# Optimization experiments

Hardware: AMD Instinct MI355X
Metric: run time of the kernel (lower is better)

## Reference

```python
"""Hybrid decoder layer: one sandwich-normalised mixer sub-layer with three parallel branches
(causal multi-scale pooling mixer, chunked gated DeltaNet, 4-head cross-attention into 256
memory tokens). Each branch is Mamba-style widened with a SiLU gate path, projected to D_MODEL,
merged by per-channel sigmoid gates computed from the normalised input, then one output projection.

Inputs:  x (BATCH, SEQ, D_MODEL), mem (BATCH, MEM_LEN, D_MODEL), per-layer parameters stacked on a
leading DEPTH axis.
Output:  (BATCH, SEQ, D_MODEL).
"""
import math
import jax, jax.numpy as jnp
from jax import lax
import numpy as np

D_MODEL = 1024
BATCH = 8
SEQ = 2048
DEPTH = 1

HEAD_DIM = 128
DN_HEADS = D_MODEL // HEAD_DIM
DN_WIDTH = DN_HEADS * HEAD_DIM
POOL_WINDOWS = (2, 4, 8, 16)
POOL_GROUPS = len(POOL_WINDOWS)
POOL_WIDTH = D_MODEL // 2
POOL_GROUP_DIM = POOL_WIDTH // POOL_GROUPS
MEM_LEN = 256
MEM_HEADS = 4
MEM_WIDTH = D_MODEL // 2
MEM_HEAD_DIM = MEM_WIDTH // MEM_HEADS
CONV_WIDTH = 4
CHUNK = 64
N_BRANCH = 3
EPS = 1e-6

IN_SPLITS = (POOL_WIDTH, POOL_WIDTH, DN_WIDTH, DN_WIDTH, DN_WIDTH, DN_HEADS, DN_HEADS,
             DN_WIDTH, MEM_WIDTH, MEM_WIDTH, N_BRANCH * D_MODEL)
IN_WIDTH = int(sum(IN_SPLITS))
IN_OFFSETS = [int(o) for o in np.cumsum(IN_SPLITS)[:-1]]


def rms_norm(x, w):
    xf = x.astype(jnp.float32)
    y = xf * lax.rsqrt(jnp.mean(xf * xf, axis=-1, keepdims=True) + EPS)
    return (y * w.astype(jnp.float32)).astype(x.dtype)


def l2norm(x):
    return x * lax.rsqrt(jnp.sum(x * x, axis=-1, keepdims=True) + EPS)


def pool_mixer(u, mix_w, scale):
    """Causal multi-scale pooling: per group, trailing-window mean minus token, group linear, scale.
    u (B,S,POOL_WIDTH); mix_w (G,GD,GD); scale (POOL_WIDTH,)."""
    B, S, _ = u.shape
    uf = u.astype(jnp.float32)
    c = jnp.cumsum(uf, axis=1)
    t = jnp.arange(1, S + 1, dtype=jnp.float32)[None, :, None]
    outs = []
    for g, w in enumerate(POOL_WINDOWS):
        sl = slice(g * POOL_GROUP_DIM, (g + 1) * POOL_GROUP_DIM)
        cg = c[..., sl]
        prev = jnp.pad(cg, ((0, 0), (w, 0), (0, 0)))[:, :S]
        mean = (cg - prev) / jnp.minimum(t, float(w))
        outs.append(mean - uf[..., sl])
    p = jnp.stack(outs, axis=2).astype(u.dtype)
    m = jnp.einsum('bsgc,gcd->bsgd', p, mix_w).reshape(B, S, POOL_WIDTH)
    return m * scale


def causal_dwconv(x, w):
    """Depthwise causal conv. x (B,S,C), w (K,C)."""
    K, C = w.shape
    return lax.conv_general_dilated(x, w[:, None, :].astype(x.dtype), window_strides=(1,),
                                    padding=[(K - 1, 0)],
                                    dimension_numbers=('NWC', 'WIO', 'NWC'),
                                    feature_group_count=C)


def gated_delta_rule(q, k, v, g, beta):
    """Chunked gated delta rule: S_t = a_t (I - b_t k_t k_t^T) S_{t-1} + b_t k_t v_t^T, o_t = S_t^T q_t.
    q,k,v (B,S,H,D) f32; g (log decay <= 0), beta (B,S,H) f32. Returns (B,S,H,Dv) f32."""
    B, S, H, Dk = q.shape
    Dv = v.shape[-1]
    N = S // CHUNK

    def chunks(t):
        return t.reshape(B, N, CHUNK, H, -1).transpose(0, 3, 1, 2, 4)

    q = chunks(l2norm(q) * (Dk ** -0.5))
    k = chunks(l2norm(k))
    v = chunks(v)
    g = g.reshape(B, N, CHUNK, H).transpose(0, 3, 1, 2)
    beta = beta.reshape(B, N, CHUNK, H).transpose(0, 3, 1, 2)
    gc = jnp.cumsum(g, axis=-1)

    tril = jnp.tril(jnp.ones((CHUNK, CHUNK), dtype=bool))
    stril = jnp.tril(jnp.ones((CHUNK, CHUNK), dtype=bool), k=-1)
    diff = gc[..., :, None] - gc[..., None, :]
    decay = jnp.where(tril, jnp.exp(jnp.where(tril, diff, 0.0)), 0.0)

    kb = k * beta[..., None]
    A = jnp.where(stril, jnp.einsum('bhnid,bhnjd->bhnij', kb, k) * decay, 0.0)
    eye = jnp.eye(CHUNK, dtype=A.dtype)
    T = lax.linalg.triangular_solve(eye + A, jnp.broadcast_to(eye, A.shape),
                                    left_side=True, lower=True, unit_diagonal=True)
    u = jnp.einsum('bhnij,bhnjd->bhnid', T, v * beta[..., None])
    w = jnp.einsum('bhnij,bhnjd->bhnid', T, kb * jnp.exp(gc)[..., None])
    a_qk = jnp.where(tril, jnp.einsum('bhnid,bhnjd->bhnij', q, k) * decay, 0.0)
    qg = q * jnp.exp(gc)[..., None]
    kd = k * jnp.exp(gc[..., -1:] - gc)[..., None]
    glast = jnp.exp(gc[..., -1])

    xs = tuple(jnp.moveaxis(t, 2, 0) for t in (u, w, a_qk, qg, kd, glast))

    def step(state, inp):
        u_n, w_n, a_n, qg_n, kd_n, gl_n = inp
        v_new = u_n - jnp.einsum('bhck,bhkv->bhcv', w_n, state)
        o = jnp.einsum('bhck,bhkv->bhcv', qg_n, state) + jnp.einsum('bhcj,bhjv->bhcv', a_n, v_new)
        state = state * gl_n[..., None, None] + jnp.einsum('bhck,bhcv->bhkv', kd_n, v_new)
        return state, o

    s0 = jnp.zeros((B, H, Dk, Dv), dtype=jnp.float32)
    _, o = lax.scan(step, s0, xs)
    return o.transpose(1, 0, 3, 2, 4).reshape(B, S, H, Dv)


def memory_attention(qm, mem_n, w_kv):
    """4-head cross-attention from sequence queries into memory tokens. qm (B,S,MEM_WIDTH)."""
    B, S, _ = qm.shape
    kv = mem_n @ w_kv
    km, vm = jnp.split(kv, 2, axis=-1)
    q = qm.reshape(B, S, MEM_HEADS, MEM_HEAD_DIM)
    km = km.reshape(B, -1, MEM_HEADS, MEM_HEAD_DIM)
    vm = vm.reshape(B, -1, MEM_HEADS, MEM_HEAD_DIM)
    s = jnp.einsum('bshd,bmhd->bhsm', q, km).astype(jnp.float32) * (MEM_HEAD_DIM ** -0.5)
    p = jax.nn.softmax(s, axis=-1).astype(vm.dtype)
    return jnp.einsum('bhsm,bmhd->bshd', p, vm).reshape(B, S, MEM_WIDTH)


def hybrid_layer(x, mem, pre_norm_w, mem_norm_w, w_in, conv_w, a_log, dt_bias, dn_norm_w,
                 pool_mix_w, pool_scale, w_mem_kv, w_proj_pool, w_proj_delta, w_proj_mem,
                 w_out, post_norm_w):
    B, S, D = x.shape
    h = rms_norm(x, pre_norm_w)
    proj = h @ w_in
    (xa, za, qd, kd, vd, a_raw, b_raw, zd, qm, zm, gate_raw) = jnp.split(proj, IN_OFFSETS, axis=-1)

    ya = pool_mixer(xa, pool_mix_w, pool_scale) * jax.nn.silu(za)

    qkv = jax.nn.silu(causal_dwconv(jnp.concatenate([qd, kd, vd], axis=-1), conv_w))
    qd, kd, vd = jnp.split(qkv, 3, axis=-1)
    shp = (B, S, DN_HEADS, HEAD_DIM)
    g = -jnp.exp(a_log.astype(jnp.float32)) * jax.nn.softplus(
        a_raw.astype(jnp.float32) + dt_bias.astype(jnp.float32))
    beta = jax.nn.sigmoid(b_raw.astype(jnp.float32))
    o = gated_delta_rule(qd.reshape(shp).astype(jnp.float32), kd.reshape(shp).astype(jnp.float32),
                         vd.reshape(shp).astype(jnp.float32), g, beta)
    yb = rms_norm(o, dn_norm_w).reshape(B, S, DN_WIDTH).astype(x.dtype) * jax.nn.silu(zd)

    yc = memory_attention(qm, rms_norm(mem, mem_norm_w), w_mem_kv) * jax.nn.silu(zm)

    gates = jax.nn.sigmoid(gate_raw).reshape(B, S, N_BRANCH, D)
    y = (gates[:, :, 0] * (ya @ w_proj_pool)
         + gates[:, :, 1] * (yb @ w_proj_delta)
         + gates[:, :, 2] * (yc @ w_proj_mem))
    out = y @ w_out
    return x + rms_norm(out, post_norm_w)


def setup_inputs(seed: int = 0) -> dict:
    key = jax.random.key(seed)
    ks = jax.random.split(key, 20)
    L, D = DEPTH, D_MODEL
    f32 = jnp.float32

    def nrm(k, shape, fan_in):
        return jax.random.normal(k, shape, f32) * (fan_in ** -0.5)

    dt = jnp.exp(jax.random.uniform(ks[8], (L, DN_HEADS), f32, math.log(1e-3), math.log(1e-1)))
    return {
        "x": jax.random.normal(ks[0], (BATCH, SEQ, D), f32),
        "mem": jax.random.normal(ks[1], (BATCH, MEM_LEN, D), f32),
        "pre_norm_w": 1.0 + 0.05 * jax.random.normal(ks[2], (L, D), f32),
        "mem_norm_w": 1.0 + 0.05 * jax.random.normal(ks[3], (L, D), f32),
        "w_in": nrm(ks[4], (L, D, IN_WIDTH), D),
        "conv_w": nrm(ks[5], (L, CONV_WIDTH, 3 * DN_WIDTH), CONV_WIDTH),
        "a_log": jnp.log(jax.random.uniform(ks[6], (L, DN_HEADS), f32, 1.0, 16.0)),
        "dt_bias": dt + jnp.log(-jnp.expm1(-dt)),
        "dn_norm_w": 1.0 + 0.05 * jax.random.normal(ks[7], (L, HEAD_DIM), f32),
        "pool_mix_w": nrm(ks[9], (L, POOL_GROUPS, POOL_GROUP_DIM, POOL_GROUP_DIM), POOL_GROUP_DIM),
        "pool_scale": 1.0 + 0.1 * jax.random.normal(ks[10], (L, POOL_WIDTH), f32),
        "w_mem_kv": nrm(ks[11], (L, D, 2 * MEM_WIDTH), D),
        "w_proj_pool": nrm(ks[12], (L, POOL_WIDTH, D), POOL_WIDTH),
        "w_proj_delta": nrm(ks[13], (L, DN_WIDTH, D), DN_WIDTH),
        "w_proj_mem": nrm(ks[14], (L, MEM_WIDTH, D), MEM_WIDTH),
        "w_out": nrm(ks[15], (L, D, D), D),
        "post_norm_w": 1.0 + 0.05 * jax.random.normal(ks[16], (L, D), f32),
    }


def reference(x, mem, pre_norm_w, mem_norm_w, w_in, conv_w, a_log, dt_bias, dn_norm_w,
              pool_mix_w, pool_scale, w_mem_kv, w_proj_pool, w_proj_delta, w_proj_mem,
              w_out, post_norm_w):
    for l in range(DEPTH):
        x = hybrid_layer(x, mem, pre_norm_w[l], mem_norm_w[l], w_in[l], conv_w[l], a_log[l],
                         dt_bias[l], dn_norm_w[l], pool_mix_w[l], pool_scale[l], w_mem_kv[l],
                         w_proj_pool[l], w_proj_delta[l], w_proj_mem[l], w_out[l], post_norm_w[l])
    return x
```

## Files before the change

kernel.hip:

```cpp
#include <hip/hip_runtime.h>
#include <hip/hip_cooperative_groups.h>
#include <cstdio>
#include <cstdint>
namespace cg = cooperative_groups;

#ifndef MK_PER_PHASE
#define MK_PER_PHASE 0
#endif

#define LAS __attribute__((address_space(3)))
typedef unsigned short bf16_t;
typedef short bf16x8 __attribute__((ext_vector_type(8)));
typedef float f32x4 __attribute__((ext_vector_type(4)));
typedef unsigned u32x4 __attribute__((ext_vector_type(4)));
typedef unsigned u32x2 __attribute__((ext_vector_type(2)));

constexpr int DM = 1024, NB = 8, SEQ = 2048, M = NB * SEQ, INW = 9232, MEML = 256;
constexpr float EPS = 1e-6f;
constexpr size_t MiB = 1u << 20;
constexpr size_t WS_WT = 0;
constexpr size_t WS_WKV = 18 * MiB;
constexpr size_t WS_WP = 20 * MiB;
constexpr size_t WS_WD = 21 * MiB;
constexpr size_t WS_WM = 23 * MiB;
// ... 352 lines not shown
            asm volatile("s_waitcnt vmcnt(0)" ::: "memory");
            const unsigned og = xb_add(&bar[XB_TOP], 1u);
            const unsigned tg = og / nx;
            if (og + 1u == (tg + 1u) * nx) xb_add(&bar[XB_TOPGEN], 1u);
            else XB_SPIN(xb_ld(&bar[XB_TOPGEN]) == tg, bar);
            __builtin_amdgcn_fence(__ATOMIC_ACQUIRE, "agent");
            xb_add(&bar[XB_XGEN(b.x)], 1u);
            asm volatile("s_waitcnt vmcnt(0)" ::: "memory");
        } else {
            XB_SPIN(xb_ld(&bar[XB_XGEN(b.x)]) == gen, bar);
            __builtin_amdgcn_fence(__ATOMIC_ACQUIRE, "agent");
            asm volatile("s_waitcnt vmcnt(0)" ::: "memory");
        }
    }
    __syncthreads();
}


struct Args {
    const float *x, *mem, *pre_w, *mem_w, *w_in, *conv_w, *a_log, *dt_bias, *dn_w, *mix_w, *pool_scale, *w_kv, *w_pp, *w_pd, *w_pm, *w_out, *post_w;
    float* out; unsigned char* ws; int ph_lo, ph_hi;
};

__device__ __forceinline__ float wave_sum(float v) {
    v += __builtin_bit_cast(float, __builtin_amdgcn_update_dpp(0, __builtin_bit_cast(int, v), 0xB1, 0xF, 0xF, false));
    v += __builtin_bit_cast(float, __builtin_amdgcn_update_dpp(0, __builtin_bit_cast(int, v), 0x4E, 0xF, 0xF, false));
    v += __builtin_bit_cast(float, __builtin_amdgcn_update_dpp(0, __builtin_bit_cast(int, v), 0x124, 0xF, 0xF, false));
    v += __builtin_bit_cast(float, __builtin_amdgcn_update_dpp(0, __builtin_bit_cast(int, v), 0x128, 0xF, 0xF, false));
    const int vi = __builtin_bit_cast(int, v);
    const float s0 = __builtin_bit_cast(float, __builtin_amdgcn_readlane(vi, 0)), s1 = __builtin_bit_cast(float, __builtin_amdgcn_readlane(vi, 16));
    const float s2 = __builtin_bit_cast(float, __builtin_amdgcn_readlane(vi, 32)), s3 = __builtin_bit_cast(float, __builtin_amdgcn_readlane(vi, 48));
    return (s0 + s1) + (s2 + s3);
}

__device__ __forceinline__ void p0_transpose_item(const float* W, int ldw, int K, bf16_t* WT, LAS float* scr, int kb, int nb, int lane) {
    const int k0 = 64 * kb, n0 = 32 * nb;
    float tv[32];
#pragma unroll
    for (int i = 0; i < 32; ++i) tv[i] = W[(size_t)(k0 + 2 * i + (lane >> 5)) * ldw + n0 + (lane & 31)];
#pragma unroll
    for (int i = 0; i < 32; ++i) scr[(2 * i + (lane >> 5)) * 33 + (lane & 31)] = tv[i];
    LDS_WAIT();
    const int c = lane & 7;
#pragma unroll
    for (int j = 0; j < 4; ++j) { const int n = (lane >> 3) + 8 * j; const LAS float* s = scr + (8 * c) * 33 + n;
        u32x4 o; o.x = pk2(s[0 * 33], s[1 * 33]); o.y = pk2(s[2 * 33], s[3 * 33]); o.z = pk2(s[4 * 33], s[5 * 33]); o.w = pk2(s[6 * 33], s[7 * 33]);
        *(u32x4*)(WT + (size_t)(n0 + n) * K + k0 + 8 * c) = o; }
    LDS_WAIT();
}

__device__ __forceinline__ void p0_prologue(const Args& a, LAS unsigned char* lds) {
    int tid_ = threadIdx.x; asm volatile("" : "+v"(tid_));
    const int tid = tid_, lane = tid & 63, wave = tid >> 6, G = gridDim.x;
    unsigned char* ws = a.ws;
    LAS float* W16 = (LAS float*)lds;
    LAS float* scr = (LAS float*)(lds + 65536 + wave * 8448);
    for (int idx = tid; idx < 4096; idx += 512) { const int i = idx >> 2, q = idx & 3; const int p = ((i >> 8) * 4 + (i & 3)) * 64 + ((i >> 2) & 63);
        *(LAS f32x4*)(W16 + (q * 1024 + p) * 4) = *(const f32x4*)(a.w_in + (size_t)i * INW + 4096 + 4 * q); }
    for (int i = blockIdx.x * 512 + tid; i < M; i += G * 512) ((float*)(ws + WS_ROWSS))[i] = 0.f;
    for (int i = blockIdx.x * 512 + tid; i < M * 8; i += G * 512) ((float*)(ws + WS_SUMSQ))[i] = 0.f;
    __syncthreads();
    const int gw = blockIdx.x * 8 + wave, NGW = G * 8;
    bf16_t* WT = (bf16_t*)(ws + WS_WT);
#define SEG(src, ldw, Kk, Nseg, dst) { const int ni = ((Kk) / 64) * ((Nseg) / 32); if (r < ni) { const int nblk = (Nseg) / 32; p0_transpose_item((src), (ldw), (Kk), (dst), scr, r / nblk, r % nblk, lane); continue; } r -= ni; }
    constexpr int NITEMS = 16 * 128 + 512 + 32;
    for (int it = gw; it < NITEMS; it += NGW) {
        int r = it;
        SEG(a.w_in + 0, INW, 1024, 512, WT)
        SEG(a.w_in + 5136, INW, 1024, 512, WT + (size_t)512 * 1024)
        SEG(a.w_in + 1024, INW, 1024, 3072, WT + (size_t)1024 * 1024)
        SEG(a.w_kv, 1024, 1024, 1024, (bf16_t*)(ws + WS_WKV))
        SEG(a.mix_w + 0 * 16384, 128, 128, 128, (bf16_t*)(ws + WS_WMIX) + 0 * 16384)
        SEG(a.mix_w + 1 * 16384, 128, 128, 128, (bf16_t*)(ws + WS_WMIX) + 1 * 16384)
        SEG(a.mix_w + 2 * 16384, 128, 128, 128, (bf16_t*)(ws + WS_WMIX) + 2 * 16384)
        SEG(a.mix_w + 3 * 16384, 128, 128, 128, (bf16_t*)(ws + WS_WMIX) + 3 * 16384)
    }
    f32x4 nwx[4], nwm[4];
#pragma unroll
    for (int j = 0; j < 4; ++j) { nwx[j] = ((const f32x4*)a.pre_w)[lane + 64 * j]; nwm[j] = ((const f32x4*)a.mem_w)[lane + 64 * j]; }
    f32x4 vnx[4];
    {   const int m = gw; const float* src = (m >= M) ? a.mem + (size_t)(m - M) * 1024 : a.x + (size_t)m * 1024;
#pragma unroll
        for (int j = 0; j < 4; ++j) vnx[j] = ((const f32x4*)src)[lane + 64 * j]; }
    for (int m = gw; m < M + NB * MEML; m += NGW) {
        const bool is_mem = m >= M;
        bf16_t* dst = is_mem ? (bf16_t*)(ws + WS_MEMN) + (size_t)(m - M) * 1024 : (bf16_t*)(ws + WS_H) + (size_t)m * 1024;
        f32x4 v[4]; float s = 0.f;
#pragma unroll
        for (int j = 0; j < 4; ++j) { v[j] = vnx[j]; s += (v[j].x * v[j].x + v[j].y * v[j].y) + (v[j].z * v[j].z + v[j].w * v[j].w); }
        {   const int m2 = (m + NGW < M + NB * MEML) ? m + NGW : m; const float* src = (m2 >= M) ? a.mem + (size_t)(m2 - M) * 1024 : a.x + (size_t)m2 * 1024;
#pragma unroll
            for (int j = 0; j < 4; ++j) vnx[j] = ((const f32x4*)src)[lane + 64 * j]; }
        const float rstd = 1.0f / sqrtf(wave_sum(s) * (1.f / 1024.f) + EPS);
#pragma unroll
        for (int j = 0; j < 4; ++j) { const f32x4 wv = is_mem ? nwm[j] : nwx[j]; v[j] = v[j] * rstd * wv;
            u32x2 o; o.x = pk2(v[j].x, v[j].y); o.y = pk2(v[j].z, v[j].w); ((u32x2*)dst)[lane + 64 * j] = o; }
        if (!is_mem) {
            f32x4 acc[4];
#pragma unroll
            for (int q = 0; q < 4; ++q) acc[q] = (f32x4){0.f, 0.f, 0.f, 0.f};
#pragma unroll
            for (int j = 0; j < 4; ++j)
#pragma unroll
                for (int e = 0; e < 4; ++e) { const float xv = v[j][e];
#pragma unroll
                    for (int q = 0; q < 4; ++q) { const f32x4 wv = *(const LAS f32x4*)(W16 + (q * 1024 + (j * 4 + e) * 64 + lane) * 4); acc[q] += xv * wv; } }
            float val = 0.f;
#pragma unroll
            for (int q = 0; q < 4; ++q)
#pragma unroll
                for (int e = 0; e < 4; ++e) { const float t = wave_sum(acc[q][e]); if (lane == q * 4 + e) val = t; }
            if (lane < 8) { const float z = val + a.dt_bias[lane]; const float sp = z > 20.f ? z : log1pf(expf(z));
                ((float*)(ws + WS_G))[(size_t)m * 8 + lane] = -expf(a.a_log[lane]) * sp; }
            else if (lane < 16) ((float*)(ws + WS_BETA))[(size_t)m * 8 + lane - 8] = 1.f / (1.f + expf(-val));
        }
    }
}

__device__ __forceinline__ void late_transposes(const Args& a, LAS unsigned char* lds, int c, int GG) {
    int tid_ = threadIdx.x; asm volatile("" : "+v"(tid_));
    const int tid = tid_, lane = tid & 63, wave = tid >> 6;
    unsigned char* ws = a.ws; bf16_t* WT = (bf16_t*)(ws + WS_WT);
    LAS float* scr = (LAS float*)(lds + wave * 8448);
    __syncthreads();
    const int gw = c * 8 + wave, NGW = GG * 8;
    constexpr int NITEMS = 16 * 160 + 256 + 512 + 256 + 512;
    for (int it = gw; it < NITEMS; it += NGW) {
        int r = it;
        SEG(a.w_in + 512, INW, 1024, 512, WT + (size_t)4096 * 1024)
        SEG(a.w_in + 4112, INW, 1024, 1024, WT + (size_t)4608 * 1024)
        SEG(a.w_in + 5648, INW, 1024, 512, WT + (size_t)5632 * 1024)
        SEG(a.w_in + 6160, INW, 1024, 3072, WT + (size_t)6144 * 1024)
        SEG(a.w_pp, 1024, 512, 1024, (bf16_t*)(ws + WS_WP))
        SEG(a.w_pd, 1024, 1024, 1024, (bf16_t*)(ws + WS_WD))
        SEG(a.w_pm, 1024, 512, 1024, (bf16_t*)(ws + WS_WM))
        SEG(a.w_out, 1024, 1024, 1024, (bf16_t*)(ws + WS_WOUT))
    }
    __syncthreads();
}
#undef SEG

__device__ __forceinline__ void chunk_load_raw(const Args& a, int item, u32x4 (&raw)[11], int tid) {
    const int n = item & 31, h = (item >> 5) & 7, b = item >> 8; const int r0 = b * SEQ + 64 * n, gci = b * 32 + n;
    const int ten = tid >> 7, cgp = tid & 15, rg = (tid >> 4) & 7;
    if (tid < 384) {
        const bf16_t* src = (const bf16_t*)(a.ws + WS_QKV) + (size_t)ten * M * 1024 + h * 128 + cgp * 8;
#pragma unroll
        for (int i = 0; i < 11; ++i) { const int rr = 8 * rg - 3 + i;
            if (rr >= 0) raw[i] = *(const u32x4*)(src + (size_t)(r0 + rr) * 1024);
            else if (n > 0) raw[i] = *(const u32x4*)((const bf16_t*)(a.ws + WS_HALO) + ((size_t)(gci - 1) * 3 + (rr + 3)) * 3072 + ten * 1024 + h * 128 + cgp * 8);
            else raw[i] = (u32x4){0u, 0u, 0u, 0u}; }
    }
}
__device__ __forceinline__ void chunk_prep_item(const Args& a, LAS unsigned char* lds, int item, u32x4 (&raw)[11], int item_next, float& gpre, float& bpre) {
    int tid_ = threadIdx.x; asm volatile("" : "+v"(tid_));
    const int tid = tid_, lane = tid & 63, wid = tid >> 6, r16 = lane & 15, qp = lane >> 4;
    const int n = item & 31, h = (item >> 5) & 7, b = item >> 8;
    const int r0 = b * SEQ + 64 * n, gci = b * 32 + n;
    unsigned char* ws = a.ws;
    bf16_t* QKV = (bf16_t*)(ws + WS_QKV);
    LAS bf16_t* Kn = (LAS bf16_t*)(lds);
    LAS bf16_t* Qn = (LAS bf16_t*)(lds + 17408);
    LAS bf16_t* VbT = (LAS bf16_t*)(lds + 34816);
    LAS bf16_t* KbgT = (LAS bf16_t*)(lds + 53248);
    LAS bf16_t* Tb = (LAS bf16_t*)(lds + 71680);
    LAS float* Ap = (LAS float*)(lds + 80896);
    LAS float* gcs = (LAS float*)(lds + 98304);
    LAS float* bts = gcs + 64;
    __syncthreads();
    if (wid == 0) {
        float g = gpre;
        const float bt = bpre;
        if (item_next >= 0) { const int n2 = item_next & 31, h2 = (item_next >> 5) & 7, b2 = item_next >> 8; const int r2 = b2 * SEQ + 64 * n2;
            gpre = ((const float*)(ws + WS_G))[(size_t)(r2 + lane) * 8 + h2]; bpre = ((const float*)(ws + WS_BETA))[(size_t)(r2 + lane) * 8 + h2]; }
#pragma unroll
        for (int o = 1; o < 64; o <<= 1) { const float t = __shfl_up(g, o); if (lane >= o) g += t; }
        gcs[lane] = g; bts[lane] = bt;
        if (lane == 63) ((float*)(ws + WS_GL))[item] = __expf(g);
    }
    __syncthreads();
    u32x4 outA[8];
    const int ten = tid >> 7, cgp = tid & 15, rg = (tid >> 4) & 7;
    if (tid < 384) {
        f32x4 cw[4][2];
#pragma unroll
        for (int j = 0; j < 4; ++j) { const float* cp = a.conv_w + (size_t)j * 3072 + ten * 1024 + h * 128 + cgp * 8; cw[j][0] = *(const f32x4*)cp; cw[j][1] = *(const f32x4*)(cp + 4); }
        float y[8][8];
#pragma unroll
        for (int i = 0; i < 8; ++i) {
#pragma unroll
            for (int e = 0; e < 8; ++e) y[i][e] = 0.f;
#pragma unroll
            for (int j = 0; j < 4; ++j) { const u32x4 rv = raw[i + j];
                y[i][0] += cw[j][0][0] * bflo(rv.x); y[i][1] += cw[j][0][1] * bfhi(rv.x); y[i][2] += cw[j][0][2] * bflo(rv.y); y[i][3] += cw[j][0][3] * bfhi(rv.y);
                y[i][4] += cw[j][1][0] * bflo(rv.z); y[i][5] += cw[j][1][1] * bfhi(rv.z); y[i][6] += cw[j][1][2] * bflo(rv.w); y[i][7] += cw[j][1][3] * bfhi(rv.w); }
#pragma unroll
            for (int e = 0; e < 8; ++e) y[i][e] = silu_f(y[i][e]);
        }
        if (item_next >= 0) chunk_load_raw(a, item_next, raw, tid);
        const float gl = gcs[63];
        if (ten < 2) {
#pragma unroll
            for (int i = 0; i < 8; ++i) { float ss = 0.f;
#pragma unroll
                for (int e = 0; e < 8; ++e) ss += y[i][e] * y[i][e];
                ss += __shfl_xor(ss, 1); ss += __shfl_xor(ss, 2); ss += __shfl_xor(ss, 4); ss += __shfl_xor(ss, 8);
                const float sc = (1.0f / sqrtf(ss + EPS)) * (ten == 0 ? 0.08838834764831845f : 1.f);
#pragma unroll
                for (int e = 0; e < 8; ++e) y[i][e] *= sc; }
        }
        if (ten == 0) {
#pragma unroll
            for (int i = 0; i < 8; ++i) { const int row = 8 * rg + i; const float eg = __expf(gcs[row]);
                u32x4 w; w.x = pk2(y[i][0], y[i][1]); w.y = pk2(y[i][2], y[i][3]); w.z = pk2(y[i][4], y[i][5]); w.w = pk2(y[i][6], y[i][7]);
                *(LAS u32x4*)(Qn + row * 136 + cgp * 8) = w;
                outA[i].x = pk2(y[i][0] * eg, y[i][1] * eg); outA[i].y = pk2(y[i][2] * eg, y[i][3] * eg); outA[i].z = pk2(y[i][4] * eg, y[i][5] * eg); outA[i].w = pk2(y[i][6] * eg, y[i][7] * eg); }
        } else if (ten == 1) {
            float f1[8], f2[8];
#pragma unroll
            for (int i = 0; i < 8; ++i) { const int row = 8 * rg + i; const float gc = gcs[row]; f1[i] = bts[row] * __expf(gc); f2[i] = __expf(gl - gc);
                u32x4 w; w.x = pk2(y[i][0], y[i][1]); w.y = pk2(y[i][2], y[i][3]); w.z = pk2(y[i][4], y[i][5]); w.w = pk2(y[i][6], y[i][7]);
                *(LAS u32x4*)(Kn + row * 136 + cgp * 8) = w; }
#pragma unroll
            for (int e = 0; e < 8; ++e) { u32x4 w;
                w.x = pk2(y[0][e] * f1[0], y[1][e] * f1[1]); w.y = pk2(y[2][e] * f1[2], y[3][e] * f1[3]); w.z = pk2(y[4][e] * f1[4], y[5][e] * f1[5]); w.w = pk2(y[6][e] * f1[6], y[7][e] * f1[7]);
                *(LAS u32x4*)(KbgT + (cgp * 8 + e) * 72 + 8 * rg) = w;
                outA[e].x = pk2(y[0][e] * f2[0], y[1][e] * f2[1]); outA[e].y = pk2(y[2][e] * f2[2], y[3][e] * f2[3]); outA[e].z = pk2(y[4][e] * f2[4], y[5][e] * f2[5]); outA[e].w = pk2(y[6][e] * f2[6], y[7][e] * f2[7]); }
        } else {
            float f1[8];
#pragma unroll
            for (int i = 0; i < 8; ++i) f1[i] = bts[8 * rg + i];
#pragma unroll
            for (int e = 0; e < 8; ++e) { u32x4 w;
                w.x = pk2(y[0][e] * f1[0], y[1][e] * f1[1]); w.y = pk2(y[2][e] * f1[2], y[3][e] * f1[3]); w.z = pk2(y[4][e] * f1[4], y[5][e] * f1[5]); w.w = pk2(y[6][e] * f1[6], y[7][e] * f1[7]);
                *(LAS u32x4*)(VbT + (cgp * 8 + e) * 72 + 8 * rg) = w; }
        }
    }
    __syncthreads();
    if (tid < 128) {
#pragma unroll
        for (int i = 0; i < 8; ++i) *(u32x4*)(QKV + (size_t)(r0 + 8 * rg + i) * 1024 + h * 128 + cgp * 8) = outA[i];
    } else if (tid < 256) {
#pragma unroll
        for (int e = 0; e < 8; ++e) { const int k = cgp * 8 + e;
            *(u32x4*)((unsigned char*)(QKV + (size_t)2 * M * 1024 + (size_t)(r0 + (k >> 1)) * 1024 + h * 128) + (k & 1) * 128 + 16 * rg) = outA[e]; }
    }
    {
        const int mat = wid >> 2, ti = wid & 3;
        const LAS bf16_t* Bm = mat ? Qn : Kn;
        f32x4 c4[4];
#pragma unroll
        for (int tj = 0; tj < 4; ++tj) c4[tj] = (f32x4){0.f, 0.f, 0.f, 0.f};
#pragma unroll
        for (int ks = 0; ks < 4; ++ks) { const bf16x8 af = *(const LAS bf16x8*)(Kn + (ti * 16 + r16) * 136 + ks * 32 + 8 * qp);
#pragma unroll
            for (int tj = 0; tj < 4; ++tj) { const bf16x8 bf = *(const LAS bf16x8*)(Bm + (tj * 16 + r16) * 136 + ks * 32 + 8 * qp); c4[tj] = MFMA16(af, bf, c4[tj]); } }
        const int j0 = ti * 16 + 4 * qp;
        const f32x4 gj = *(const LAS f32x4*)(gcs + j0);
#pragma unroll
        for (int tj = 0; tj < 4; ++tj) { const int i = tj * 16 + r16; const float gi = gcs[i]; f32x4 v;
#pragma unroll
            for (int e = 0; e < 4; ++e) { const int j = j0 + e; const float d = __expf(fminf(gi - gj[e], 0.f)); const bool keep = mat ? (j <= i) : (j < i); v[e] = keep ? c4[tj][e] * d : 0.f; }
            if (mat == 0) { v = v * bts[i];
#pragma unroll
                for (int e = 0; e < 4; ++e) Ap[i * 68 + e * 16 + ti * 4 + qp] = v[e]; }
            else { u32x2 o; o.x = pk2(v[0], v[1]); o.y = pk2(v[2], v[3]); *(u32x2*)((bf16_t*)(ws + WS_AQK) + (size_t)item * 4096 + i * 64 + j0) = o; } }
    }
    __syncthreads();
    if (wid < 4) {
        const int ph = lane & 3, c = 16 * wid + (lane >> 2);
        float t[16];
#pragma unroll
        for (int m = 0; m < 16; ++m) t[m] = 0.f;
        f32x4 cf[3][4];
#define LOADROW(ii, slot) do { _Pragma("unroll") for (int m4 = 0; m4 < 4; ++m4) if (m4 * 16 < (ii) && (ii) < 64) cf[slot][m4] = *(const LAS f32x4*)(Ap + (ii) * 68 + ph * 16 + 4 * m4); } while (0)
        LOADROW(0, 0); LOADROW(1, 1); LOADROW(2, 2);
#pragma unroll
        for (int i = 0; i < 64; ++i) {
            float acc0 = 0.f, acc1 = 0.f;
#pragma unroll
            for (int m4 = 0; m4 * 16 < i; ++m4) { const f32x4 av = cf[i % 3][m4];
                acc0 += av[0] * t[4 * m4];
                if ((4 * m4 + 1) * 4 < i) acc1 += av[1] * t[4 * m4 + 1];
                if ((4 * m4 + 2) * 4 < i) acc0 += av[2] * t[4 * m4 + 2];
                if ((4 * m4 + 3) * 4 < i) acc1 += av[3] * t[4 * m4 + 3]; }
            __builtin_amdgcn_sched_barrier(0);
            LOADROW(i + 3, i % 3);
            __builtin_amdgcn_sched_barrier(0);
            float acc = acc0 + acc1;
            acc += __builtin_bit_cast(float, __builtin_amdgcn_update_dpp(0, __builtin_bit_cast(int, acc), 0xB1, 0xF, 0xF, false));
            acc += __builtin_bit_cast(float, __builtin_amdgcn_update_dpp(0, __builtin_bit_cast(int, acc), 0x4E, 0xF, 0xF, false));
            const float val = ((c == i) ? 1.f : 0.f) - acc;
            t[i >> 2] = (ph == (i & 3)) ? val : t[i >> 2];
        }
#undef LOADROW
#pragma unroll
        for (int m = 0; m < 16; ++m) Tb[(4 * m + ph) * 72 + c] = (bf16_t)f2bf(t[m]);
    }
    __syncthreads();
    {
        f32x4 cu[4], cwv[4];
#pragma unroll
        for (int ct = 0; ct < 4; ++ct) { cu[ct] = (f32x4){0.f, 0.f, 0.f, 0.f}; cwv[ct] = (f32x4){0.f, 0.f, 0.f, 0.f}; }
#pragma unroll
        for (int ks = 0; ks < 2; ++ks) {
            const bf16x8 vb = *(const LAS bf16x8*)(VbT + (16 * wid + r16) * 72 + ks * 32 + 8 * qp);
            const bf16x8 kb = *(const LAS bf16x8*)(KbgT + (16 * wid + r16) * 72 + ks * 32 + 8 * qp);
#pragma unroll
            for (int ct = 0; ct < 4; ++ct) { const bf16x8 tf = *(const LAS bf16x8*)(Tb + (16 * ct + r16) * 72 + ks * 32 + 8 * qp);
                cu[ct] = MFMA16(tf, vb, cu[ct]); cwv[ct] = MFMA16(kb, tf, cwv[ct]); }
        }
#pragma unroll
        for (int ct = 0; ct < 4; ++ct) {
            u32x2 o; o.x = pk2(cu[ct][0], cu[ct][1]); o.y = pk2(cu[ct][2], cu[ct][3]);
            ((u32x2*)(ws + WS_U))[(((size_t)item * 8 + wid) * 4 + ct) * 64 + lane] = o;
            u32x2 w2; w2.x = pk2(-cwv[ct][0], -cwv[ct][1]); w2.y = pk2(-cwv[ct][2], -cwv[ct][3]);
            *(u32x2*)(QKV + (size_t)M * 1024 + (size_t)(r0 + 16 * ct + r16) * 1024 + h * 128 + 16 * wid + 4 * qp) = w2;
        }
    }
}

__device__ __forceinline__ bf16x8 ldA_perm(const LAS bf16_t* p) {
    const u32x2 lo = *(const LAS u32x2*)p, hi = *(const LAS u32x2*)(p + 16);
    u32x4 v; v.x = lo.x; v.y = lo.y; v.z = hi.x; v.w = hi.y; return __builtin_bit_cast(bf16x8, v);
}
__device__ __forceinline__ bf16x8 packB(f32x4 t0, f32x4 t1) {
    u32x4 v; v.x = pk2(t0[0], t0[1]); v.y = pk2(t0[2], t0[3]); v.z = pk2(t1[0], t1[1]); v.w = pk2(t1[2], t1[3]); return __builtin_bit_cast(bf16x8, v);
}
constexpr int SC_W = 0, SC_QG = 18432, SC_AQK = 36864, SC_KDT = 47104, SC_BUF = 67584, SC_RED = 2 * SC_BUF, SC_RSTD = SC_RED + 2048;

__device__ __forceinline__ void scan_load(const Args& a, int bh, int n, u32x4 (&stg)[7]) {
    const int tid = threadIdx.x, b = bh >> 3, h = bh & 7; const int r0 = b * SEQ + 64 * n; const int item = bh * 32 + n;
    const bf16_t* QKV = (const bf16_t*)(a.ws + WS_QKV);
    const int c = tid >> 4, k8 = tid & 15;
#pragma unroll
    for (int i = 0; i < 2; ++i) {
        stg[i] = *(const u32x4*)(QKV + (size_t)M * 1024 + (size_t)(r0 + c + 32 * i) * 1024 + h * 128 + k8 * 8);
        stg[2 + i] = *(const u32x4*)(QKV + (size_t)(r0 + c + 32 * i) * 1024 + h * 128 + k8 * 8);
        stg[4 + i] = *(const u32x4*)(QKV + (size_t)2 * M * 1024 + (size_t)(r0 + c + 32 * i) * 1024 + h * 128 + k8 * 8);
    }
    stg[6] = *(const u32x4*)((const bf16_t*)(a.ws + WS_AQK) + (size_t)item * 4096 + tid * 8);
}
__device__ __forceinline__ void st_perm(LAS unsigned char* rowp  , int a4  , u32x4 v) {
    const int p0 = (a4 & 1) * 16 + (a4 >> 1) * 4;
    u32x2 lo; lo.x = v.x; lo.y = v.y; u32x2 hi; hi.x = v.z; hi.y = v.w;
    *(LAS u32x2*)(rowp + p0 * 2) = lo; *(LAS u32x2*)(rowp + (p0 + 8) * 2) = hi;
}
__device__ __forceinline__ void scan_store(LAS unsigned char* buf, const u32x4 (&stg)[7]) {
    const int tid = threadIdx.x; const int c = tid >> 4, k8 = tid & 15;
#pragma unroll
    for (int i = 0; i < 2; ++i) {
        st_perm(buf + SC_W + ((c + 32 * i) * 144 + (k8 >> 2) * 32) * 2, k8 & 3, stg[i]);
        st_perm(buf + SC_QG + ((c + 32 * i) * 144 + (k8 >> 2) * 32) * 2, k8 & 3, stg[2 + i]);
        const int line = c + 32 * i, k = line * 2 + (k8 >> 3), c8 = k8 & 7;
        st_perm(buf + SC_KDT + (k * 80 + (c8 >> 2) * 32) * 2, c8 & 3, stg[4 + i]);
    }
    { const int cc = tid >> 3, j8 = tid & 7; st_perm(buf + SC_AQK + (cc * 80 + (j8 >> 2) * 32) * 2, j8 & 3, stg[6]); }
}
__device__ __forceinline__ float dpp_add16(float v) {
    v += __builtin_bit_cast(float, __builtin_amdgcn_update_dpp(0, __builtin_bit_cast(int, v), 0xB1, 0xF, 0xF, false));
    v += __builtin_bit_cast(float, __builtin_amdgcn_update_dpp(0, __builtin_bit_cast(int, v), 0x4E, 0xF, 0xF, false));
    v += __builtin_bit_cast(float, __builtin_amdgcn_update_dpp(0, __builtin_bit_cast(int, v), 0x124, 0xF, 0xF, false));
    v += __builtin_bit_cast(float, __builtin_amdgcn_update_dpp(0, __builtin_bit_cast(int, v), 0x128, 0xF, 0xF, false));
    return v;
}
#define LDA128(p) (*(const LAS bf16x8*)(p))

struct ScanSet { u32x4 stg[7]; u32x2 u[4]; float gl; };
__device__ __forceinline__ void scan_load_set(const Args& a, int bh, int n, ScanSet& t, int lane, int wid) {
    scan_load(a, bh, n, t.stg);
#pragma unroll
    for (int ct = 0; ct < 4; ++ct) t.u[ct] = ((const u32x2*)(a.ws + WS_U))[(((size_t)(bh * 32 + n) * 8 + wid) * 4 + ct) * 64 + lane];
    t.gl = ((const float*)(a.ws + WS_GL))[bh * 32 + n];
}
__device__ __forceinline__ void scan_step(const Args& a, LAS unsigned char* lds, int bh, int n, f32x4 (&S)[8], ScanSet& T, float dnw, int lane, int wid, int r16, int qp, bool accum) {
    const int tid = threadIdx.x, b = bh >> 3, h = bh & 7;
    bf16_t* Y = (bf16_t*)a.out;
    LAS unsigned char* buf = lds + (n & 1) * SC_BUF;
    const float gl = T.gl;
    f32x4 vn[4], o[4];
#pragma unroll
    for (int ct = 0; ct < 4; ++ct) { const u32x2 uu = T.u[ct];
        vn[ct] = (f32x4){bflo(uu.x), bfhi(uu.x), bflo(uu.y), bfhi(uu.y)}; o[ct] = (f32x4){0.f, 0.f, 0.f, 0.f}; }
    __builtin_amdgcn_sched_barrier(0);
    if (n + 1 < 32) scan_load_set(a, bh, n + 1, T, lane, wid);
    __builtin_amdgcn_sched_barrier(0);
    bf16x8 sb[4];
#pragma unroll
    for (int s = 0; s < 4; ++s) sb[s] = packB(S[2 * s], S[2 * s + 1]);
    const LAS bf16_t* Wb = (const LAS bf16_t*)(buf + SC_W); const LAS bf16_t* QGb = (const LAS bf16_t*)(buf + SC_QG);
    const LAS bf16_t* AQb = (const LAS bf16_t*)(buf + SC_AQK); const LAS bf16_t* KDb = (const LAS bf16_t*)(buf + SC_KDT);
    bf16x8 fa[8], fb[8];
#define SB() __builtin_amdgcn_sched_barrier(0)
#define LD_VO2(f, ca, cb, sh) do { _Pragma("unroll") for (int s_ = 0; s_ < 2; ++s_) { \
        f[4 * s_ + 0] = LDA128(Wb + (16 * (ca) + r16) * 144 + 32 * ((sh) + s_) + 8 * qp); f[4 * s_ + 1] = LDA128(Wb + (16 * (cb) + r16) * 144 + 32 * ((sh) + s_) + 8 * qp); \
        f[4 * s_ + 2] = LDA128(QGb + (16 * (ca) + r16) * 144 + 32 * ((sh) + s_) + 8 * qp); f[4 * s_ + 3] = LDA128(QGb + (16 * (cb) + r16) * 144 + 32 * ((sh) + s_) + 8 * qp); } } while (0)
#define MM_VO2(f, ca, cb, sh) do { _Pragma("unroll") for (int s_ = 0; s_ < 2; ++s_) { \
        vn[ca] = MFMA16(f[4 * s_ + 0], sb[(sh) + s_], vn[ca]); vn[cb] = MFMA16(f[4 * s_ + 1], sb[(sh) + s_], vn[cb]); \
        o[ca] = MFMA16(f[4 * s_ + 2], sb[(sh) + s_], o[ca]); o[cb] = MFMA16(f[4 * s_ + 3], sb[(sh) + s_], o[cb]); } } while (0)
#define LD_AQ(f) do { _Pragma("unroll") for (int c_ = 0; c_ < 4; ++c_) { f[c_] = LDA128(AQb + (16 * c_ + r16) * 80 + 8 * qp); f[4 + c_] = LDA128(AQb + (16 * c_ + r16) * 80 + 32 + 8 * qp); } } while (0)
#define MM_AQ(f) do { _Pragma("unroll") for (int c_ = 0; c_ < 4; ++c_) o[c_] = MFMA16(f[c_], vb[0], o[c_]); _Pragma("unroll") for (int c_ = 0; c_ < 4; ++c_) o[c_] = MFMA16(f[4 + c_], vb[1], o[c_]); } while (0)
#define LD_KD(f, k0) do { _Pragma("unroll") for (int c_ = 0; c_ < 4; ++c_) { f[c_] = LDA128(KDb + (16 * ((k0) + c_) + r16) * 80 + 8 * qp); f[4 + c_] = LDA128(KDb + (16 * ((k0) + c_) + r16) * 80 + 32 + 8 * qp); } } while (0)
#define MM_KD(f, k0) do { _Pragma("unroll") for (int c_ = 0; c_ < 4; ++c_) S[(k0) + c_] = MFMA16(f[c_], vb[0], S[(k0) + c_] * gl); _Pragma("unroll") for (int c_ = 0; c_ < 4; ++c_) S[(k0) + c_] = MFMA16(f[4 + c_], vb[1], S[(k0) + c_]); } while (0)
    LD_VO2(fa, 0, 1, 0); LD_VO2(fb, 0, 1, 2); SB();
    MM_VO2(fa, 0, 1, 0); SB(); LD_VO2(fa, 2, 3, 0); SB();
    MM_VO2(fb, 0, 1, 2); SB(); LD_VO2(fb, 2, 3, 2); SB();
    MM_VO2(fa, 2, 3, 0); SB(); LD_AQ(fa); SB();
    MM_VO2(fb, 2, 3, 2); SB(); LD_KD(fb, 0); SB();
    bf16x8 vb[2];
#pragma unroll
    for (int s = 0; s < 2; ++s) vb[s] = packB(vn[2 * s], vn[2 * s + 1]);
    MM_AQ(fa); SB(); LD_KD(fa, 4); SB();
    MM_KD(fb, 0); SB();
    MM_KD(fa, 4); SB();
#undef SB
#undef LD_VO2
#undef MM_VO2
#undef LD_AQ
#undef MM_AQ
#undef LD_KD
#undef MM_KD
    {
        float v16[16];
#pragma unroll
        for (int ct = 0; ct < 4; ++ct)
#pragma unroll
            for (int e = 0; e < 4; ++e) v16[4 * ct + e] = o[ct][e] * o[ct][e];
#define DPPF(x, ctrl) __builtin_bit_cast(float, __builtin_amdgcn_update_dpp(0, __builtin_bit_cast(int, (x)), (ctrl), 0xF, 0xF, false))
        float w8[8], w4[4], w2[2];
        const bool b3 = r16 & 8, b2 = r16 & 4, b1 = r16 & 2, b0 = r16 & 1;
#pragma unroll
        for (int j = 0; j < 8; ++j) { const float keep = b3 ? v16[j + 8] : v16[j], send = b3 ? v16[j] : v16[j + 8]; w8[j] = keep + DPPF(send, 0x128); }
#pragma unroll
        for (int j = 0; j < 4; ++j) { const float keep = b2 ? w8[j + 4] : w8[j], send = b2 ? w8[j] : w8[j + 4]; w4[j] = keep + DPPF(send, 0x141); }
#pragma unroll
        for (int j = 0; j < 2; ++j) { const float keep = b1 ? w4[j + 2] : w4[j], send = b1 ? w4[j] : w4[j + 2]; w2[j] = keep + DPPF(send, 0x1B); }
        const float keep = b0 ? w2[1] : w2[0], send = b0 ? w2[0] : w2[1];
        const float tot = keep + DPPF(send, 0xB1);
#undef DPPF
        if (accum) atomicAdd((float*)(a.ws + WS_SUMSQ) + (size_t)(b * SEQ + 64 * n + 16 * (r16 >> 2) + 4 * qp + (r16 & 3)) * 8 + h, tot);
    }
    if (n + 1 < 32) scan_store(lds + ((n + 1) & 1) * SC_BUF, T.stg);
    const int rowb = b * SEQ + 64 * n;
#pragma unroll
    for (int ct = 0; ct < 4; ++ct)
#pragma unroll
        for (int e = 0; e < 4; ++e) Y[(size_t)(rowb + 16 * ct + 4 * qp + e) * 2048 + 512 + h * 128 + 16 * wid + r16] = (bf16_t)f2bf(o[ct][e] * dnw);
    __syncthreads();
}

__device__ __forceinline__ void scan_bh(const Args& a, LAS unsigned char* lds, int bh, bool accum = true) {
    int tid_ = threadIdx.x; asm volatile("" : "+v"(tid_));
    const int tid = tid_, lane = tid & 63, wid = tid >> 6, r16 = lane & 15, qp = lane >> 4;
// ... 47 lines not shown
    for (int dt = 0; dt < 8; ++dt) o[dt] = (f32x4){0.f, 0.f, 0.f, 0.f};
#pragma unroll
    for (int s = 0; s < 8; ++s) { const bf16x8 pb = packB(sc[2 * s], sc[2 * s + 1]);
#pragma unroll
        for (int dt = 0; dt < 8; ++dt) o[dt] = MFMA16(ldA_perm(Vt + (16 * dt + r16) * 264 + 32 * s + 4 * qp), pb, o[dt]); }
    const float inv = 1.f / sum;
    bf16_t* Y = (bf16_t*)a.out;
#pragma unroll
    for (int dt = 0; dt < 8; ++dt) { u32x2 w; w.x = pk2(o[dt][0] * inv, o[dt][1] * inv); w.y = pk2(o[dt][2] * inv, o[dt][3] * inv);
        *(u32x2*)(Y + (size_t)qrow * 2048 + 1536 + head * 128 + 16 * dt + 4 * qp) = w; }
}

__device__ __forceinline__ void pool_item(const Args& a, LAS unsigned char* lds, int item) {
    int tid_ = threadIdx.x; asm volatile("" : "+v"(tid_));
    const int tid = tid_, lane = tid & 63, wid = tid >> 6, r16 = lane & 15, qp = lane >> 4;
    const int g = item & 3, tt = (item >> 2) & 31, b = item >> 7;
    LAS bf16_t* Xs = (LAS bf16_t*)lds;
    LAS bf16_t* Ps = (LAS bf16_t*)(lds + 20480);
    const bf16_t* XA = (const bf16_t*)(a.ws + WS_XA);
    const int t0 = tt * 64;
    __syncthreads();
    for (int p = tid; p < 1280; p += 512) { const int row = p >> 4, c8 = p & 15; const int t = t0 - 16 + row; u32x4 v = (u32x4){0u, 0u, 0u, 0u};
        if (t >= 0) v = *(const u32x4*)(XA + (size_t)(b * SEQ + t) * 512 + g * 128 + c8 * 8);
        *(LAS u32x4*)(Xs + row * 128 + c8 * 8) = v; }
    __syncthreads();
    {
        const int c = tid & 127, rgp = tid >> 7, w = 2 << g; float sum = 0.f;
        for (int j = 1; j < w; ++j) sum += bflo((unsigned)Xs[(16 + 16 * rgp - j) * 128 + c]);
        const float invw = 1.f / (float)w;
#pragma unroll 4
        for (int i = 0; i < 16; ++i) { const int row = 16 * rgp + i; const float xv = bflo((unsigned)Xs[(16 + row) * 128 + c]); sum += xv;
            const int t = t0 + row; const float mean = (t + 1 >= w) ? sum * invw : sum / (float)(t + 1);
            Ps[row * 136 + c] = (bf16_t)f2bf(mean - xv);
            sum -= bflo((unsigned)Xs[(16 + row - (w - 1)) * 128 + c]); }
    }
    __syncthreads();
    const bf16_t* WX = (const bf16_t*)(a.ws + WS_WMIX) + g * 16384;
    f32x4 acc[4];
#pragma unroll
    for (int t4 = 0; t4 < 4; ++t4) acc[t4] = (f32x4){0.f, 0.f, 0.f, 0.f};
#pragma unroll
    for (int s = 0; s < 4; ++s) { const bf16x8 af = *(const bf16x8*)(WX + (16 * wid + r16) * 128 + 32 * s + 8 * qp);
#pragma unroll
        for (int t4 = 0; t4 < 4; ++t4) acc[t4] = MFMA16(af, *(const LAS bf16x8*)(Ps + (16 * t4 + r16) * 136 + 32 * s + 8 * qp), acc[t4]); }
    const f32x4 psc = *(const f32x4*)(a.pool_scale + g * 128 + 16 * wid + 4 * qp);
    bf16_t* Y = (bf16_t*)a.out;
#pragma unroll
    for (int t4 = 0; t4 < 4; ++t4) { u32x2 w2; w2.x = pk2(acc[t4][0] * psc[0], acc[t4][1] * psc[1]); w2.y = pk2(acc[t4][2] * psc[2], acc[t4][3] * psc[3]);
        *(u32x2*)(Y + (size_t)(b * SEQ + t0 + 16 * t4 + r16) * 2048 + g * 128 + 16 * wid + 4 * qp) = w2; }
}

#ifndef REP_P0
#define REP_P0 1
#endif
#ifndef REP_P1
#define REP_P1 1
#endif
#ifndef REP_P3
#define REP_P3 1
#endif
#ifndef REP_P5
#define REP_P5 1
#endif
#define P0_BODY if (IN(0)) p0_prologue(a, lds);
#define P1_BODY \
    if (IN(1)) { \
        {   pg8::Gemm g{(const bf16_t*)(ws + WS_H), (const bf16_t*)(ws + WS_WT), 1024, 1024, 1024}; pg8::StaticOrder S; S.init(M, 4096, G, bx); \
            pg8::EpiStage1 E{(bf16_t*)(ws + WS_XA), (bf16_t*)(ws + WS_QM), (bf16_t*)(ws + WS_QKV), (bf16_t*)(ws + WS_HALO)}; \
            pg8::gemm_phase(lds, g, S, E); } \
    }
#ifndef REP_SCAN
#define REP_SCAN 1
#endif
#ifndef REP_ATTN
#define REP_ATTN 1
#endif
#ifndef REP_POOL
#define REP_POOL 1
#endif
#define P3_BODY \
    if (IN(3)) { \
        unsigned* kvcnt = (unsigned*)(ws + WS_CTL) + 8192; \
        if (G >= 128) { \
            if (bx < 64) { for (int rep = 0; rep < REP_SCAN; ++rep) scan_bh(a, lds, bx, rep == 0); } \
            else { const int c = bx - 64, GG = G - 64; \
                if (c < 32) { \
                    pg8::OneUnit S1; \
                    if (c < 16) { S1.u.pm = c >> 1; S1.u.pn = c & 1; pg8::Gemm g{(const bf16_t*)(ws + WS_MEMN), (const bf16_t*)(ws + WS_WKV), 1024, 1024, 1024}; pg8::EpiPlain E{(bf16_t*)(ws + WS_KMEM), 512}; pg8::gemm_phase(lds, g, S1, E); } \
                    else { S1.u.pm = (c - 16) >> 3; S1.u.pn = (c - 16) & 7; pg8::Gemm g{(const bf16_t*)(ws + WS_WKV) + (size_t)512 * 1024, (const bf16_t*)(ws + WS_MEMN), 1024, 1024, 1024}; pg8::EpiPlain E{(bf16_t*)(ws + WS_VMEMT), 2048}; pg8::gemm_phase(lds, g, S1, E); } \
                    asm volatile("s_waitcnt vmcnt(0)" ::: "memory"); __syncthreads(); \
                    if (tid == 0) { __builtin_amdgcn_fence(__ATOMIC_RELEASE, "agent"); asm volatile("s_waitcnt vmcnt(0)" ::: "memory"); __hip_atomic_fetch_add(kvcnt, 1u, __ATOMIC_RELAXED, __HIP_MEMORY_SCOPE_AGENT); } \
                } \
                bool kv_ok = false; \
                for (int it = c; it < 1024 * REP_POOL + 512 * REP_ATTN; it += GG) { \
                    if (it < 1024 * REP_POOL) pool_item(a, lds, it & 1023); \
                    else { \
                        if (!kv_ok) { if (tid == 0) { unsigned sp = 0; while (__hip_atomic_load(kvcnt, __ATOMIC_RELAXED, __HIP_MEMORY_SCOPE_AGENT) < 32u) { __builtin_amdgcn_s_sleep(2); if (++sp > (1u << 20)) break; } \
                                __builtin_amdgcn_fence(__ATOMIC_ACQUIRE, "agent"); asm volatile("s_waitcnt vmcnt(0)" ::: "memory"); } __syncthreads(); kv_ok = true; } \
                        attn_item(a, lds, (it - 1024 * REP_POOL) & 511); } } \
                late_transposes(a, lds, c, GG); } \
        } else { \
            for (int it = bx; it < 32; it += G) { pg8::OneUnit S1; \
                    if (it < 16) { S1.u.pm = it >> 1; S1.u.pn = it & 1; pg8::Gemm g{(const bf16_t*)(ws + WS_MEMN), (const bf16_t*)(ws + WS_WKV), 1024, 1024, 1024}; pg8::EpiPlain E{(bf16_t*)(ws + WS_KMEM), 512}; pg8::gemm_phase(lds, g, S1, E); } \
                    else { S1.u.pm = (it - 16) >> 3; S1.u.pn = (it - 16) & 7; pg8::Gemm g{(const bf16_t*)(ws + WS_WKV) + (size_t)512 * 1024, (const bf16_t*)(ws + WS_MEMN), 1024, 1024, 1024}; pg8::EpiPlain E{(bf16_t*)(ws + WS_VMEMT), 2048}; pg8::gemm_phase(lds, g, S1, E); } } \
            xcd_barrier(xbar); \
            for (int it = bx; it < 64 + 512 + 1024; it += G) { if (it < 64) scan_bh(a, lds, it); else if (it < 576) attn_item(a, lds, it - 64); else pool_item(a, lds, it - 576); } \
            late_transposes(a, lds, bx, G); \
        } \
    }
#define P5_BODY \
    if (IN(5)) { \
        pg8::StaticOrder SO; SO.init(M, 1024, G, bx); \
        pg8::OneUnit S1; \
        if (SO.next(0, S1.u)) { \
            bf16_t* Y = (bf16_t*)(ws + WS_Y); const bf16_t* YC = (const bf16_t*)a.out; const bf16_t* GT = (const bf16_t*)(ws + WS_GATE); \
            {   pg8::Gemm g{YC, (const bf16_t*)(ws + WS_WP), 2048, 512, 512}; pg8::EpiProj<0> E{GT, Y}; pg8::gemm_phase(lds, g, S1, E); } \
            {   pg8::Gemm g{YC + 512, (const bf16_t*)(ws + WS_WD), 2048, 1024, 1024}; pg8::EpiProj<1> E{GT, Y}; pg8::gemm_phase(lds, g, S1, E); } \
            {   pg8::Gemm g{YC + 1536, (const bf16_t*)(ws + WS_WM), 2048, 512, 512}; pg8::EpiProj<2> E{GT, Y}; pg8::gemm_phase(lds, g, S1, E); } \
        } \
    }
__global__ void __launch_bounds__(512, 2) hybrid_fwd(Args a) {
    extern __shared__ __attribute__((aligned(16))) unsigned char lds_raw[];
    LAS unsigned char* lds = (LAS unsigned char*)lds_raw;
    const int G = gridDim.x, bx = blockIdx.x, tid = threadIdx.x;
    unsigned char* ws = a.ws;
    const int lo = a.ph_lo, hi = a.ph_hi;
    volatile LAS unsigned* xst = (volatile LAS unsigned*)(lds + LDS_BYTES - 16);
    if (tid < 4) xst[tid] = 0u;
    __syncthreads();
    XcdBarrier xbar; xbar.bar = (unsigned*)(ws + WS_CTL); xbar.x = 0; xbar.st = xst;
    if (hi - lo > 1) xbar = xcd_barrier_post((unsigned*)(ws + WS_CTL), xst);
    if (lo == 0x7fffffff) cg::this_grid().sync();
#define IN(k) (lo <= (k) && (k) < hi)
#define SEAM(k) do { if (IN(k) && IN((k) + 1)) xcd_barrier(xbar); } while (0)
    P0_BODY
#if REP_P0 > 1
    xcd_barrier(xbar);
    P0_BODY
#endif
    SEAM(0);
#ifndef REP_P12
#define REP_P12 1
#endif
    for (int rep12 = 0; rep12 < REP_P12; ++rep12) {
    if (rep12) xcd_barrier(xbar);
    P1_BODY
#if REP_P1 > 1
    xcd_barrier(xbar);
    P1_BODY
#endif
    SEAM(1);
#ifndef NO_P2
    if (IN(2)) { u32x4 raw[11]; float gpre = 0.f, bpre = 0.f; if (bx < 2048) { chunk_load_raw(a, bx, raw, tid); if (tid < 64) { const int n2 = bx & 31, h2 = (bx >> 5) & 7, b2 = bx >> 8; const int r2 = b2 * SEQ + 64 * n2; gpre = ((const float*)(ws + WS_G))[(size_t)(r2 + tid) * 8 + h2]; bpre = ((const float*)(ws + WS_BETA))[(size_t)(r2 + tid) * 8 + h2]; } }
        for (int it = bx; it < 2048; it += G) chunk_prep_item(a, lds, it, raw, (it + G < 2048) ? it + G : -1, gpre, bpre); }
#endif
    }
    SEAM(2);
    P3_BODY
#if REP_P3 > 1
    xcd_barrier(xbar);
    P3_BODY
#endif
    SEAM(3);
    if (IN(4)) {
        {   pg8::Gemm g{(const bf16_t*)(ws + WS_H), (const bf16_t*)(ws + WS_WT) + (size_t)4096 * 1024, 1024, 1024, 1024}; pg8::StaticOrder S; S.init(M, 2048, G, bx);
            pg8::EpiZ E{(bf16_t*)a.out, (const float*)(ws + WS_SUMSQ)}; pg8::gemm_phase(lds, g, S, E); }
        {   pg8::Gemm g{(const bf16_t*)(ws + WS_H), (const bf16_t*)(ws + WS_WT) + (size_t)6144 * 1024, 1024, 1024, 1024}; pg8::StaticOrder S; S.init(M, 3072, G, bx);
            pg8::EpiGate E{(bf16_t*)(ws + WS_GATE)}; pg8::gemm_phase(lds, g, S, E); }
    }
    SEAM(4);
    P5_BODY
#if REP_P5 > 1
    xcd_barrier(xbar);
    P5_BODY
#endif
    SEAM(5);
    if (IN(6)) {
        pg8::Gemm g{(const bf16_t*)(ws + WS_Y), (const bf16_t*)(ws + WS_WOUT), 1024, 1024, 1024}; pg8::StaticOrder S; S.init(M, 1024, G, bx);
        pg8::EpiOutNorm E{a.out, a.x, a.post_w, (float*)(ws + WS_ROWSS), (unsigned*)(ws + WS_CTL) + 4096};
        pg8::gemm_phase(lds, g, S, E);
    }
#undef IN
#undef SEAM
}

extern "C" void kernel_launch(void* const* d_in, const int* in_sizes, int n_in, void* d_out, int out_size, void* d_ws, size_t ws_size, hipStream_t stream) {
    static int grid = 0;
    if (grid == 0) {
        if (n_in != 17 || out_size != M * DM || ws_size < WS_END) { fprintf(stderr, "kernel_launch: unexpected shapes (n_in %d out %d ws %zu)\n", n_in, out_size, ws_size); grid = -1; return; }
        int dev = 0, cus = 0, per_cu = 0;
        hipGetDevice(&dev); hipDeviceGetAttribute(&cus, hipDeviceAttributeMultiprocessorCount, dev);
        if (hipFuncSetAttribute((const void*)hybrid_fwd, hipFuncAttributeMaxDynamicSharedMemorySize, LDS_BYTES) != hipSuccess) { fprintf(stderr, "kernel_launch: hipFuncSetAttribute failed\n"); grid = -1; return; }
        if (hipOccupancyMaxActiveBlocksPerMultiprocessor(&per_cu, (const void*)hybrid_fwd, 512, LDS_BYTES) != hipSuccess || per_cu < 1) { fprintf(stderr, "kernel_launch: occupancy query gives %d\n", per_cu); per_cu = 1; }
        (void)hipGetLastError();
        grid = cus * 1;
        if (grid > 256) grid = 256;
    }
    if (grid < 0) return;
    Args a{};
    a.x = (const float*)d_in[0]; a.mem = (const float*)d_in[1]; a.pre_w = (const float*)d_in[2]; a.mem_w = (const float*)d_in[3]; a.w_in = (const float*)d_in[4];
    a.conv_w = (const float*)d_in[5]; a.a_log = (const float*)d_in[6]; a.dt_bias = (const float*)d_in[7]; a.dn_w = (const float*)d_in[8]; a.mix_w = (const float*)d_in[9];
    a.pool_scale = (const float*)d_in[10]; a.w_kv = (const float*)d_in[11]; a.w_pp = (const float*)d_in[12]; a.w_pd = (const float*)d_in[13]; a.w_pm = (const float*)d_in[14];
    a.w_out = (const float*)d_in[15]; a.post_w = (const float*)d_in[16];
    a.out = (float*)d_out; a.ws = (unsigned char*)d_ws;
#if MK_PER_PHASE
    for (int p = 0; p < 7; ++p) { a.ph_lo = p; a.ph_hi = p + 1; hipLaunchKernelGGL(hybrid_fwd, dim3(grid), dim3(512), LDS_BYTES, stream, a); }
#else
    a.ph_lo = 0; a.ph_hi = 7;
    if (hipMemsetAsync((char*)d_ws + WS_CTL, 0, 65536, stream) != hipSuccess) { fprintf(stderr, "kernel_launch: memset of the barrier words failed\n"); return; }
    void* args[] = {&a};
    hipError_t e = hipLaunchCooperativeKernel((const void*)hybrid_fwd, dim3(grid), dim3(512), args, LDS_BYTES, stream);
    if (e != hipSuccess) fprintf(stderr, "kernel_launch: cooperative launch failed: %s (grid %d)\n", hipGetErrorString(e), grid);
#endif
}
```

Before: 761.3 us.

## Pair chunk-prep items so the triangular solve runs on all eight waves

The chunked DeltaNet prep phase now processes two items per block iteration in three stages: both items' loads and A matrices, then one shared triangular-inverse stage where waves 0-3 handle item 0 and waves 4-7 handle item 1, then each item's U/W MFMA stage. Before, only four of eight waves did the serial 64-step forward substitution, so half the block sat idle. LDS buffers are duplicated per item set, which raises shared-memory use and may lower occupancy. The stage-0 call for the second item also reuses the single raw/gpre prefetch registers, so the prefetch chain has to line up with the new call order.

```diff
diff --git a/kernel.hip b/kernel.hip
--- a/kernel.hip
+++ b/kernel.hip
@@ -528,7 +528,7 @@
             else raw[i] = (u32x4){0u, 0u, 0u, 0u}; }
     }
 }
-__device__ __forceinline__ void chunk_prep_item(const Args& a, LAS unsigned char* lds, int item, u32x4 (&raw)[11], int item_next, float& gpre, float& bpre) {
+__device__ __forceinline__ void chunk_prep_item(const Args& a, LAS unsigned char* lds, int item, u32x4 (&raw)[11], int item_next, float& gpre, float& bpre, int set, int stage, int nvalid) {
     int tid_ = threadIdx.x; asm volatile("" : "+v"(tid_));
     const int tid = tid_, lane = tid & 63, wid = tid >> 6, r16 = lane & 15, qp = lane >> 4;
     const int n = item & 31, h = (item >> 5) & 7, b = item >> 8;
@@ -537,13 +537,15 @@
     bf16_t* QKV = (bf16_t*)(ws + WS_QKV);
     LAS bf16_t* Kn = (LAS bf16_t*)(lds);
     LAS bf16_t* Qn = (LAS bf16_t*)(lds + 17408);
-    LAS bf16_t* VbT = (LAS bf16_t*)(lds + 34816);
-    LAS bf16_t* KbgT = (LAS bf16_t*)(lds + 53248);
-    LAS bf16_t* Tb = (LAS bf16_t*)(lds + 71680);
-    LAS float* Ap = (LAS float*)(lds + 80896);
-    LAS float* gcs = (LAS float*)(lds + 98304);
+    const int sset = (stage == 1) ? (wid >> 2) : set;
+    LAS bf16_t* Tb = (LAS bf16_t*)(lds + sset * 9216);
+    LAS bf16_t* VbT = (LAS bf16_t*)(lds + 34816 + sset * 36864);
+    LAS bf16_t* KbgT = (LAS bf16_t*)(lds + 53248 + sset * 36864);
+    LAS float* Ap = (LAS float*)(lds + 108544 + sset * 17408);
+    LAS float* gcs = (LAS float*)(lds + 143360 + sset * 512);
     LAS float* bts = gcs + 64;
     __syncthreads();
+    if (stage == 0) {
     if (wid == 0) {
         float g = gpre;
         const float bt = bpre;
@@ -642,9 +644,9 @@
                 for (int e = 0; e < 4; ++e) Ap[i * 68 + e * 16 + ti * 4 + qp] = v[e]; }
             else { u32x2 o; o.x = pk2(v[0], v[1]); o.y = pk2(v[2], v[3]); *(u32x2*)((bf16_t*)(ws + WS_AQK) + (size_t)item * 4096 + i * 64 + j0) = o; } }
     }
-    __syncthreads();
-    if (wid < 4) {
-        const int ph = lane & 3, c = 16 * wid + (lane >> 2);
+    }
+    if (stage == 1 && (wid >> 2) < nvalid) {
+        const int ph = lane & 3, c = 16 * (wid & 3) + (lane >> 2);
         float t[16];
 #pragma unroll
         for (int m = 0; m < 16; ++m) t[m] = 0.f;
@@ -673,8 +675,7 @@
 #pragma unroll
         for (int m = 0; m < 16; ++m) Tb[(4 * m + ph) * 72 + c] = (bf16_t)f2bf(t[m]);
     }
-    __syncthreads();
-    {
+    if (stage == 2) {
         f32x4 cu[4], cwv[4];
 #pragma unroll
         for (int ct = 0; ct < 4; ++ct) { cu[ct] = (f32x4){0.f, 0.f, 0.f, 0.f}; cwv[ct] = (f32x4){0.f, 0.f, 0.f, 0.f}; }
@@ -1028,7 +1029,17 @@
     SEAM(1);
 #ifndef NO_P2
     if (IN(2)) { u32x4 raw[11]; float gpre = 0.f, bpre = 0.f; if (bx < 2048) { chunk_load_raw(a, bx, raw, tid); if (tid < 64) { const int n2 = bx & 31, h2 = (bx >> 5) & 7, b2 = bx >> 8; const int r2 = b2 * SEQ + 64 * n2; gpre = ((const float*)(ws + WS_G))[(size_t)(r2 + tid) * 8 + h2]; bpre = ((const float*)(ws + WS_BETA))[(size_t)(r2 + tid) * 8 + h2]; } }
-        for (int it = bx; it < 2048; it += G) chunk_prep_item(a, lds, it, raw, (it + G < 2048) ? it + G : -1, gpre, bpre); }
+#pragma unroll 1
+        for (int it0 = bx; it0 < 2048; it0 += 2 * G) {
+            const int it1 = it0 + G; const int nvalid = (it1 < 2048) ? 2 : 1;
+#pragma unroll 1
+            for (int ms = 0; ms < 5; ++ms) {
+                const int st = (ms < 2) ? 0 : (ms == 2 ? 1 : 2); const int st_set = (ms == 1 || ms == 4) ? 1 : 0;
+                if (st != 1 && st_set == 1 && nvalid < 2) continue;
+                const int itc = st_set ? it1 : it0;
+                chunk_prep_item(a, lds, itc, raw, (itc + G < 2048) ? itc + G : -1, gpre, bpre, st_set, st, nvalid);
+            }
+        } }
 #endif
     }
     SEAM(2);
```

Measured after the change: 755.5 us. About the same (-0.8%).
